# Performance work log

Measured on AMD Instinct MI355X. Metric: run time of the kernel, lower is better.

Reference implementation:

```python
import math
import jax
import jax.numpy as jnp
from jax import lax
import numpy as np

D_MODEL = 1024
BATCH = 8
SEQ = 8192
DEPTH = 2

GRID_W = 64
HEAD_DIM = 64
N_BRANCH = 4
BRANCH_W = 512
A_HEADS = 4
A_QK_W = A_HEADS * 2 * HEAD_DIM
A_V_W = A_HEADS * 2 * HEAD_DIM
B_PATTERNS = ((128, 1), (512, 4), (2048, 16))
B_HEADS = 8
B_QBLOCK = 64
B_W = B_HEADS * HEAD_DIM
C_HEADS = 8
C_W = C_HEADS * HEAD_DIM
NA_KH = 8
NA_KW = 16
NA_COLBLOCK = 16
NA_COLSPAN = 32
D_HEADS = 8
D_KV_HEADS = 2
D_Q_W = D_HEADS * HEAD_DIM
D_KV_W = D_KV_HEADS * HEAD_DIM
ROPE_THETA = 10000.0
Q_BLOCK = 128
D_FF = 4 * D_MODEL
GATE_W = N_BRANCH * D_MODEL
IN_W = 2 * A_QK_W + A_V_W + 3 * B_W * 3 + 3 * C_W + D_Q_W + 2 * D_KV_W + GATE_W
EPS = 1e-6
NEG_INF = -1e30
F32 = jnp.float32


def rms_norm(x, g):
    xf = x.astype(F32)
    y = xf * lax.rsqrt(jnp.mean(xf * xf, axis=-1, keepdims=True) + EPS)
    return (y * g.astype(F32)).astype(x.dtype)


def alibi_slopes(n):
    return jnp.asarray(np.array([2.0 ** (-8.0 * (i + 1) / n) for i in range(n)], dtype=np.float32))


def split_cols(x, sizes):
    points, acc = [], 0
    for s in sizes[:-1]:
        acc += s
        points.append(acc)
    return jnp.split(x, points, axis=-1)


def diff_attention(q, k, v, lam, subln_g, out_scale):
    B_, S, H = q.shape[:3]
    nb = S // Q_BLOCK
    slopes = alibi_slopes(H)
    pos = jnp.arange(S)
    scale = HEAD_DIM ** -0.5
    qb = q.reshape(B_, nb, Q_BLOCK, H, 2, HEAD_DIM).transpose(1, 0, 2, 3, 4, 5)

    def block(args):
        i, qi = args
        tq = i * Q_BLOCK + jnp.arange(Q_BLOCK)
        dist = jnp.abs(tq[:, None] - pos[None, :]).astype(F32)
        bias = -slopes[:, None, None] * dist[None]
        s = jnp.einsum('bqhcd,bshcd->bhcqs', qi, k, preferred_element_type=F32) * scale
        p = jax.nn.softmax(s + bias[None, :, None], axis=-1)
        a = p[:, :, 0] - lam * p[:, :, 1]
        return jnp.einsum('bhqs,bshe->bqhe', a.astype(v.dtype), v)

    o = lax.map(block, (jnp.arange(nb), qb))
    o = o.transpose(1, 0, 2, 3, 4).reshape(B_, S, H, 2 * HEAD_DIM)
    o = rms_norm(o, subln_g) * out_scale
    return o.reshape(B_, S, H * 2 * HEAD_DIM)


def dilated_pattern(q, k, v, dil, radius, slopes):
    B_, S, H, Dh = q.shape
    L = S // dil
    nb = -(-L // B_QBLOCK)
    Lp = nb * B_QBLOCK
    pad = Lp - L

    def to_sub(x):
        return x.reshape(B_, L, dil, H, Dh).transpose(0, 2, 1, 3, 4)

    qs = jnp.pad(to_sub(q), ((0, 0), (0, 0), (0, pad), (0, 0), (0, 0)))
    ks = jnp.pad(to_sub(k), ((0, 0), (0, 0), (radius, pad + radius), (0, 0), (0, 0)))
    vs = jnp.pad(to_sub(v), ((0, 0), (0, 0), (radius, pad + radius), (0, 0), (0, 0)))
    span = B_QBLOCK + 2 * radius
    kidx = jnp.arange(nb)[:, None] * B_QBLOCK + jnp.arange(span)[None, :]
    kb = ks[:, :, kidx]
    vb = vs[:, :, kidx]
    qb = qs.reshape(B_, dil, nb, B_QBLOCK, H, Dh)
    qpos = jnp.arange(Lp).reshape(nb, B_QBLOCK)
    kpos = kidx - radius
    rel = kpos[:, None, :] - qpos[:, :, None]
    valid = (jnp.abs(rel) <= radius) & (kpos[:, None, :] >= 0) & (kpos[:, None, :] < L)
    dist = (jnp.abs(rel) * dil).astype(F32)
    bias = -slopes[None, :, None, None] * dist[:, None]
    s = jnp.einsum('bjnqhd,bjnkhd->bjnhqk', qb, kb, preferred_element_type=F32) * (Dh ** -0.5) + bias
    s = jnp.where(valid[:, None], s, NEG_INF)
    m = jnp.max(s, axis=-1)
    p = jnp.exp(s - m[..., None])
    den = jnp.sum(p, axis=-1)
    o = jnp.einsum('bjnhqk,bjnkhd->bjnqhd', p.astype(v.dtype), vb, preferred_element_type=F32)
    o = o / den.transpose(0, 1, 2, 4, 3)[..., None]
    o = o.reshape(B_, dil, Lp, H, Dh)[:, :, :L].transpose(0, 2, 1, 3, 4).reshape(B_, S, H, Dh)

    def back(t):
        t = t.transpose(0, 1, 2, 4, 3).reshape(B_, dil, Lp, H)[:, :, :L]
        return t.transpose(0, 2, 1, 3).reshape(B_, S, H)

    return o, back(m), back(den)


def dilated_mixture(b_qkv):
    B_, S = b_qkv.shape[:2]
    slopes = alibi_slopes(B_HEADS)
    outs, ms, dens = [], [], []
    for g, (window, dil) in enumerate(B_PATTERNS):
        o, m, den = dilated_pattern(b_qkv[:, :, g, 0], b_qkv[:, :, g, 1], b_qkv[:, :, g, 2],
                                    dil, window // (2 * dil), slopes)
        outs.append(o)
        ms.append(m)
        dens.append(den)
    m_star = jnp.max(jnp.stack(ms), axis=0)
    ws = [d * jnp.exp(m - m_star) for d, m in zip(dens, ms)]
    num = ws[0][..., None] * outs[0]
    tot = ws[0]
    for w, o in zip(ws[1:], outs[1:]):
        num = num + w[..., None] * o
        tot = tot + w
    out = num / tot[..., None]
    return out.astype(b_qkv.dtype).reshape(B_, S, B_W)


def neighbourhood_attention(q, k, v, rpb):
    B_, S, H, Dh = q.shape
    rows = S // GRID_W
    kh = min(NA_KH, rows)
    ncb = GRID_W // NA_COLBLOCK
    K = kh * NA_COLSPAN
    qg = q.reshape(B_, rows, GRID_W, H, Dh)
    kg = k.reshape(B_, rows, GRID_W, H, Dh)
    vg = v.reshape(B_, rows, GRID_W, H, Dh)
    qcol = jnp.arange(GRID_W).reshape(ncb, NA_COLBLOCK)
    qstart = jnp.clip(qcol - NA_KW // 2, 0, GRID_W - NA_KW)
    kstart = jnp.clip(jnp.arange(ncb) * NA_COLBLOCK - NA_KW // 2, 0, GRID_W - NA_COLSPAN)
    kcol = kstart[:, None] + jnp.arange(NA_COLSPAN)[None, :]
    col_ok = (kcol[:, None, :] >= qstart[:, :, None]) & (kcol[:, None, :] < qstart[:, :, None] + NA_KW)
    mask = jnp.broadcast_to(col_ok[:, :, None, :], (ncb, NA_COLBLOCK, kh, NA_COLSPAN)).reshape(ncb, NA_COLBLOCK, K)
    col_idx = jnp.clip(kcol[:, None, :] - qcol[:, :, None] + NA_KW - 1, 0, 2 * NA_KW - 2)

    def row_fn(r):
        rs = jnp.clip(r - kh // 2, 0, rows - kh)
        kr = lax.dynamic_slice_in_dim(kg, rs, kh, axis=1)[:, :, kcol]
        vr = lax.dynamic_slice_in_dim(vg, rs, kh, axis=1)[:, :, kcol]
        kr = kr.transpose(0, 2, 1, 3, 4, 5).reshape(B_, ncb, K, H, Dh)
        vr = vr.transpose(0, 2, 1, 3, 4, 5).reshape(B_, ncb, K, H, Dh)
        qr = lax.dynamic_index_in_dim(qg, r, axis=1, keepdims=False).reshape(B_, ncb, NA_COLBLOCK, H, Dh)
        row_idx = rs + jnp.arange(kh) - r + NA_KH - 1
        bias = rpb[:, row_idx[None, None, :, None], col_idx[:, :, None, :]]
        bias = bias.reshape(H, ncb, NA_COLBLOCK, K).astype(F32)
        s = jnp.einsum('bcqhd,bckhd->bhcqk', qr, kr, preferred_element_type=F32) * (Dh ** -0.5) + bias[None]
        s = jnp.where(mask[None, None], s, NEG_INF)
        p = jax.nn.softmax(s, axis=-1)
        o = jnp.einsum('bhcqk,bckhd->bcqhd', p.astype(vr.dtype), vr)
        return o.reshape(B_, GRID_W, H, Dh)

    o = lax.map(row_fn, jnp.arange(rows))
    return o.transpose(1, 0, 2, 3, 4).reshape(B_, S, H * Dh)


def _rotate(x, pos):
    n = x.shape[-1] // 2
    inv = ROPE_THETA ** (-jnp.arange(n, dtype=F32) / n)
    ang = pos.astype(F32)[:, None] * inv[None, :]
    cos = jnp.cos(ang)[None, :, None, :]
    sin = jnp.sin(ang)[None, :, None, :]
    x1, x2 = x[..., :n], x[..., n:]
    return jnp.concatenate([x1 * cos - x2 * sin, x2 * cos + x1 * sin], axis=-1)


def axial_rope(x, row_pos, col_pos):
    xf = x.astype(F32)
    half = x.shape[-1] // 2
    out = jnp.concatenate([_rotate(xf[..., :half], row_pos), _rotate(xf[..., half:], col_pos)], axis=-1)
    return out.astype(x.dtype)


def gqa_attention(q, k, v):
    B_, S, Hq, Dh = q.shape
    Hkv = k.shape[2]
    rep = Hq // Hkv
    nb = S // Q_BLOCK
    qb = q.reshape(B_, nb, Q_BLOCK, Hkv, rep, Dh).transpose(1, 0, 2, 3, 4, 5)

    def block(qi):
        s = jnp.einsum('bqgrd,bsgd->bgrqs', qi, k, preferred_element_type=F32) * (Dh ** -0.5)
        p = jax.nn.softmax(s, axis=-1)
        return jnp.einsum('bgrqs,bsgd->bqgrd', p.astype(v.dtype), v)

    o = lax.map(block, qb)
    return o.transpose(1, 0, 2, 3, 4, 5).reshape(B_, S, Hq * Dh)


def setup_inputs(seed: int = 0) -> dict:
    key = jax.random.key(seed)
    ks = jax.random.split(key, 14)

    def nrm(k, shape, scale):
        return scale * jax.random.normal(k, shape, F32)

    return {
        'x': nrm(ks[0], (BATCH, SEQ, D_MODEL), 1.0),
        'norm_mix': 1.0 + nrm(ks[1], (DEPTH, D_MODEL), 0.05),
        'w_in': nrm(ks[2], (DEPTH, D_MODEL, IN_W), D_MODEL ** -0.5),
        'b_gate': nrm(ks[3], (DEPTH, GATE_W), 0.1),
        'diff_lambda': nrm(ks[4], (DEPTH, 4, HEAD_DIM), 0.1),
        'diff_subln': 1.0 + nrm(ks[5], (DEPTH, 2 * HEAD_DIM), 0.05),
        'na_rpb': nrm(ks[6], (DEPTH, C_HEADS, 2 * NA_KH - 1, 2 * NA_KW - 1), 0.1),
        'qk_norm': 1.0 + nrm(ks[7], (DEPTH, 2, HEAD_DIM), 0.05),
        'w_branch': nrm(ks[8], (DEPTH, N_BRANCH, BRANCH_W, D_MODEL), BRANCH_W ** -0.5),
        'w_out': nrm(ks[9], (DEPTH, D_MODEL, D_MODEL), D_MODEL ** -0.5),
        'norm_ffn': 1.0 + nrm(ks[10], (DEPTH, D_MODEL), 0.05),
        'w_ff1': nrm(ks[11], (DEPTH, D_MODEL, D_FF), D_MODEL ** -0.5),
        'w_ff2': nrm(ks[12], (DEPTH, D_FF, D_MODEL), D_FF ** -0.5),
        'norm_final': 1.0 + nrm(ks[13], (D_MODEL,), 0.05),
    }


def reference(x, norm_mix, w_in, b_gate, diff_lambda, diff_subln, na_rpb, qk_norm, w_branch, w_out,
              norm_ffn, w_ff1, w_ff2, norm_final):
    B_, S, _ = x.shape
    pos = jnp.arange(S)
    row_pos = pos // GRID_W
    col_pos = pos % GRID_W
    sizes = [A_QK_W, A_QK_W, A_V_W, len(B_PATTERNS) * 3 * B_W, C_W, C_W, C_W, D_Q_W, D_KV_W, D_KV_W, GATE_W]
    for l in range(DEPTH):
        h = rms_norm(x, norm_mix[l])
        proj = jnp.einsum('bsd,de->bse', h, w_in[l])
        a_q, a_k, a_v, b_qkv, c_q, c_k, c_v, d_q, d_k, d_v, gate = split_cols(proj, sizes)

        lamp = diff_lambda[l].astype(F32)
        lam_init = 0.8 - 0.6 * math.exp(-0.3 * l)
        lam = jnp.exp(jnp.sum(lamp[0] * lamp[1])) - jnp.exp(jnp.sum(lamp[2] * lamp[3])) + lam_init
        y_a = diff_attention(a_q.reshape(B_, S, A_HEADS, 2, HEAD_DIM), a_k.reshape(B_, S, A_HEADS, 2, HEAD_DIM),
                             a_v.reshape(B_, S, A_HEADS, 2 * HEAD_DIM), lam, diff_subln[l], 1.0 - lam_init)

        y_b = dilated_mixture(b_qkv.reshape(B_, S, len(B_PATTERNS), 3, B_HEADS, HEAD_DIM))

        y_c = neighbourhood_attention(c_q.reshape(B_, S, C_HEADS, HEAD_DIM), c_k.reshape(B_, S, C_HEADS, HEAD_DIM),
                                      c_v.reshape(B_, S, C_HEADS, HEAD_DIM), na_rpb[l])

        qd = axial_rope(rms_norm(d_q.reshape(B_, S, D_HEADS, HEAD_DIM), qk_norm[l, 0]), row_pos, col_pos)
        kd = axial_rope(rms_norm(d_k.reshape(B_, S, D_KV_HEADS, HEAD_DIM), qk_norm[l, 1]), row_pos, col_pos)
        y_d = gqa_attention(qd, kd, d_v.reshape(B_, S, D_KV_HEADS, HEAD_DIM))

# ... rest of the reference not shown
```

## Files before the change

### kernel.hip

```cpp
#include <hip/hip_runtime.h>
#include <hip/hip_cooperative_groups.h>
#include <hip/hip_bf16.h>
#include <cstdio>
#include <cstdint>
#include <cmath>
namespace cg = cooperative_groups;

constexpr int BATCH = 8, SEQ = 8192, DM = 1024, NTOK = BATCH * SEQ, INW = 12544, DFF = 4096, DEPTH = 2;
constexpr int GB = 2, TG = GB * SEQ, NGRP = BATCH / GB;
constexpr float EPS = 1e-6f;
constexpr float LOG2E = 1.4426950408889634f;
constexpr float C2 = 0.125f * LOG2E;
constexpr int COL_AQ = 0, COL_AK = 512, COL_AV = 1024, COL_B = 1536, COL_CQ = 6144, COL_CK = 6656, COL_CV = 7168, COL_DQ = 7680, COL_DK = 8192, COL_DV = 8320, COL_GATE = 8448;
constexpr size_t MiB = 1u << 20;
constexpr size_t WS_WIN = 0, WS_WBR = 49 * MiB, WS_WOUT = 57 * MiB, WS_W1 = 61 * MiB, WS_W2 = 77 * MiB, WS_STAT = 93 * MiB, WS_H = 96 * MiB, WS_ATMP = 128 * MiB,
                 WS_BTMP = 160 * MiB, WS_Y = 208 * MiB, WS_MERGED = 272 * MiB, WS_Z = 304 * MiB, WS_PROJ = 432 * MiB, WS_NRM = 824 * MiB, WS_BAR = 824 * MiB + 512 * 1024, WS_END = 825 * MiB;
constexpr int LDS_BYTES = 147456, TAB_OFF = 131072, MISC_OFF = 147072;

#define LAS __attribute__((address_space(3)))
typedef unsigned short bf16_t;
typedef short bf16x8 __attribute__((ext_vector_type(8)));
typedef float f32x4 __attribute__((ext_vector_type(4)));
typedef unsigned u32x4 __attribute__((ext_vector_type(4)));
typedef unsigned u32x2 __attribute__((ext_vector_type(2)));
// ... 368 lines not shown
    } while (0)
  int t = 1;
  for (; t + 5 < NT; t += 2) {
    STEP(pB0, pB1, pA0, pA1, t, true, true, true);     WAIT_BAR(2); RESC(); ROT();
    STEP(pA0, pA1, pB0, pB1, t + 1, true, true, true); WAIT_BAR(2); RESC(); ROT();
  }
  #define ENDW(tt) do { if ((tt) + 3 < NT) { WAIT_BAR(2); } else if ((tt) + 2 < NT) { WAIT_BAR(1); } else { WAIT_BAR(0); } } while (0)
  for (; t + 1 < NT; t += 2) {
    STEP(pB0, pB1, pA0, pA1, t, (t + 3 < NT), (t + 1 < NT), (t + 1 < NT));         ENDW(t);     RESC(); ROT();
    STEP(pA0, pA1, pB0, pB1, t + 1, (t + 4 < NT), (t + 2 < NT), (t + 2 < NT));     ENDW(t + 1); RESC(); ROT();
  }
  STEP(pB0, pB1, pA0, pA1, NT - 1, false, false, false); RESC();
  { float sacc = pB0[0] + pB0[1]; _Pragma("unroll") for (int r = 2; r < 16; ++r) sacc += pB0[r]; _Pragma("unroll") for (int r = 0; r < 16; ++r) sacc += pB1[r]; l_reg += sacc;
    pw0 = (u32x4){PKW(pB0, 0), PKW(pB0, 2), PKW(pB0, 4), PKW(pB0, 6)}; pw1 = (u32x4){PKW(pB0, 8), PKW(pB0, 10), PKW(pB0, 12), PKW(pB0, 14)}; pw2 = (u32x4){PKW(pB1, 0), PKW(pB1, 2), PKW(pB1, 4), PKW(pB1, 6)}; pw3 = (u32x4){PKW(pB1, 8), PKW(pB1, 10), PKW(pB1, 12), PKW(pB1, 14)};
    SBAR(); pv(o, vb0 + sl_cur, PAF(0), PAF(1), PAF(2), PAF(3)); }
  #undef PKW
  #undef PAF
  #undef VFR
  #undef PIN
  #undef MX3
  #undef GAPA
  #undef GAPB
  #undef EX
  #undef VRD
  #undef KRD
  #undef STEP
  #undef ENDW
  { auto rr = __builtin_amdgcn_permlane32_swap(__float_as_uint(l_reg), __float_as_uint(l_reg), false, false); l_reg = __uint_as_float(rr[0]) + __uint_as_float(rr[1]); }
  if (MODE == MB) { if (hi == 0) { float* sp = A_.stat + (wid * QBLK + r32) * A_.ss; sp[0] = mhat; sp[1] = l_reg; } }
  if (hi == 0) wsf[32 + r32] = l_reg; asm volatile("s_waitcnt lgkmcnt(0)" ::: "memory");
  float rli[16];
  #pragma unroll
  for (int r = 0; r < 16; ++r) rli[r] = __builtin_amdgcn_rcpf(wsf[32 + crow(r, hi)]);
  bf16* Ow = A_.O + (wid * QBLK) * A_.os;
  { bf16* stg = (bf16*)(shm + LDS_OST) + wid * 2048;
    #pragma unroll
    for (int r = 0; r < 16; ++r) { const int orow = crow(r, hi);
      #pragma unroll
      for (int d0 = 0; d0 < 2; ++d0) stg[orow * 64 + d0 * 32 + r32] = __float2bfloat16(o[d0][r] * rli[r]); }
    asm volatile("s_waitcnt lgkmcnt(0)" ::: "memory");
    #pragma unroll
    for (int i = 0; i < 4; ++i) { const int row = i * 8 + (lane >> 3), ch = lane & 7; const u32x4 v = *(const u32x4*)(stg + row * 64 + ch * 8); *(u32x4*)(Ow + row * A_.os + ch * 8) = v; } }
  asm volatile("s_waitcnt lgkmcnt(0)\n\ts_barrier" ::: "memory");
  #undef DMA_K
  #undef DMA_V
  #undef TT
  #undef CMASK
  #undef CIN
  #undef NEGM_SET
  #undef START
  #undef RESC
  #undef ROT
}
#undef SBAR
#undef WAIT_BAR
}

__device__ __forceinline__ void transpose_item(const float* W, int K, int N, bf16_t* WT, LAS float* scr, int item, int lane) {
    const int nblk = N / 32, kb = item / nblk, nb = item % nblk, k0 = 64 * kb, n0 = 32 * nb;
#pragma unroll 8
    for (int i = 0; i < 32; ++i) { const int kk = 2 * i + (lane >> 5); scr[kk * 33 + (lane & 31)] = W[(size_t)(k0 + kk) * N + n0 + (lane & 31)]; }
    asm volatile("s_waitcnt lgkmcnt(0)" ::: "memory");
    const int c = lane & 7;
#pragma unroll
    for (int j = 0; j < 4; ++j) { const int n = (lane >> 3) + 8 * j; const LAS float* s = scr + (8 * c) * 33 + n;
        u32x4 o; o.x = pk2(s[0 * 33], s[1 * 33]); o.y = pk2(s[2 * 33], s[3 * 33]); o.z = pk2(s[4 * 33], s[5 * 33]); o.w = pk2(s[6 * 33], s[7 * 33]);
        *(u32x4*)(WT + (size_t)(n0 + n) * K + k0 + 8 * c) = o; }
    asm volatile("s_waitcnt lgkmcnt(0)" ::: "memory");
}
__device__ __forceinline__ void rms_row_bf16(const float* xrow, const float* g, bf16_t* orow, int lane) {
    const f32x4* xr = (const f32x4*)xrow + lane; const f32x4* gr = (const f32x4*)g + lane;
    f32x4 v[4]; float s = 0.f;
#pragma unroll
    for (int j = 0; j < 4; ++j) { v[j] = xr[64 * j]; s += (v[j].x * v[j].x + v[j].y * v[j].y) + (v[j].z * v[j].z + v[j].w * v[j].w); }
    const float rs = rsqrtf(wave_sum(s) * (1.f / DM) + EPS);
    u32x2* o8 = (u32x2*)orow + lane;
#pragma unroll
    for (int j = 0; j < 4; ++j) { const f32x4 gg = gr[64 * j]; u32x2 w; w.x = pk2(v[j].x * rs * gg.x, v[j].y * rs * gg.y); w.y = pk2(v[j].z * rs * gg.z, v[j].w * rs * gg.w); o8[64 * j] = w; }
}
__device__ __forceinline__ void sincos_red(float a, float& s, float& c) {
    const float q = rintf(a * 0.636619772367581f); const int iq = (int)q;
    float r = fmaf(q, -1.5703125f, a); r = fmaf(q, -4.837512969970703125e-4f, r); r = fmaf(q, -7.54978995489188216e-8f, r);
    const float r2 = r * r;
    const float sp = r + r * r2 * (-1.6666654611e-1f + r2 * (8.3321608736e-3f + r2 * (-1.9515295891e-4f)));
    const float cp = 1.0f - 0.5f * r2 + r2 * r2 * (4.166664568298827e-2f + r2 * (-1.388731625493765e-3f + r2 * 2.443315711809948e-5f));
    const int k = iq & 3;
    s = (k == 0) ? sp : (k == 1) ? cp : (k == 2) ? -sp : -cp;
    c = (k == 0) ? cp : (k == 1) ? -sp : (k == 2) ? -cp : sp;
}

#define XB_TMO      128
#define XB_XCNT(j)  (256  + 64 * (j))
#define XB_XSUB(j)  (1280 + 64 * (j))
#define XB_XGEN(j)  (2304 + 64 * (j))
#define XB_TOP      3328
#define XB_TOPGEN   3392
#define XCD_BAR_WORDS 3456
#define XB_SPIN_CAP (1u << 18)

__device__ __forceinline__ unsigned xb_ld(unsigned* p)              { return __hip_atomic_load(p, __ATOMIC_RELAXED, __HIP_MEMORY_SCOPE_AGENT); }
__device__ __forceinline__ unsigned xb_add(unsigned* p, unsigned v) { return __hip_atomic_fetch_add(p, v, __ATOMIC_RELAXED, __HIP_MEMORY_SCOPE_AGENT); }
__device__ __forceinline__ unsigned xb_xcc_id() { return (unsigned)__builtin_amdgcn_s_getreg((3 << 11) | 20) & 0xFu; }
#define XB_SPIN(cond, bar) do { unsigned _sp = 0; while (cond) { __builtin_amdgcn_s_sleep(1); \
    if ((++_sp & 255u) == 0u) { if (xb_ld(&(bar)[XB_TMO])) break; if (_sp > XB_SPIN_CAP) { atomicAdd(&(bar)[XB_TMO], 1u); break; } } } } while (0)

struct XcdBarrier {
// ... 116 lines not shown

    for (int l = 0; l < DEPTH; ++l) {
        const float lam_init = 0.8f - 0.6f * __expf(-0.3f * (float)l);
        float lam;
        { FRESH_LANE(); const float* lp = diff_lambda + l * 256; const float a = lp[lane] * lp[64 + lane], b = lp[128 + lane] * lp[192 + lane]; lam = expf(wave_sum(a)) - expf(wave_sum(b)) + lam_init; lam = __uint_as_float(__builtin_amdgcn_readfirstlane(__float_as_uint(lam))); }
        const float out_scale = 1.f - lam_init;
        { FRESH_LANE(); LAS float* tab = (LAS float*)(ldsl + TAB_OFF); for (int i = tid; i < 8 * 465; i += 512) tab[i] = na_rpb[l * 8 * 465 + i] * LOG2E; }
        __syncthreads();
        for (int grp = 0; grp < NGRP; ++grp) {
            const size_t tok0 = (size_t)grp * TG;
            const float* xsrc = (l == 0) ? x_in : xout;
            {
                pg8::Gemm g{H, WinT + (size_t)l * INW * DM, DM, DM, DM, 1 << 30, 0}; pg8::StaticOrder S; S.init(TG, INW, G, bx);
                if (bx == 0) { for (int i = tid0; i < 1024 + 16; i += 512) NRMQ[i] = 0u; }
                pg8::Epi<0> E{PROJ, nullptr, nullptr, b_gate + l * 4096, INW};
                pg8::gemm_phase(ldsl, g, S, E);
            }
            xcd_barrier(xbar);
            {
                FRESH_LANE();
                const float inv = exp2f(-(float)(lane & 15) * 0.8304820237218406f);
                const float gq = qk_norm[l * 128 + lane], gk = qk_norm[l * 128 + 64 + lane];
                const int per = (TG + NGW - 1) / NGW;
                float mq = 0.f, mk = 0.f; int cu = -1;
                for (int i = 0; i < per; ++i) {
                    const int m = gw * per + i; if (m >= TG) break;
                    if ((m >> 8) != cu) { if (cu >= 0 && (lane & 7) == 0) { atomicMax(NRMQ + cu * 8 + (lane >> 3), __float_as_uint(mq)); atomicMax(NRMK + (cu >> 5) * 8 + (lane >> 3), __float_as_uint(mk)); } cu = m >> 8; mq = 0.f; mk = 0.f; }
                    const int s = (int)((tok0 + m) % SEQ); const float pos = (float)((lane < 32) ? (s >> 6) : (s & 63));
                    float sn, cs; sincos_red(pos * inv, sn, cs);
                    { const bf16_t* ar = PROJ + (size_t)m * INW; const u32x4 qv = *(const u32x4*)(ar + COL_AQ + lane * 8), kv = *(const u32x4*)(ar + COL_AK + lane * 8);
                      float nq = 0.f, nk = 0.f;
#pragma unroll
                      for (int e = 0; e < 4; ++e) { nq += bflo(qv[e]) * bflo(qv[e]) + bfhi(qv[e]) * bfhi(qv[e]); nk += bflo(kv[e]) * bflo(kv[e]) + bfhi(kv[e]) * bfhi(kv[e]); }
                      nq += __shfl_xor(nq, 1); nk += __shfl_xor(nk, 1); nq += __shfl_xor(nq, 2); nk += __shfl_xor(nk, 2); nq += __shfl_xor(nq, 4); nk += __shfl_xor(nk, 4);
                      mq = fmaxf(mq, sqrtf(nq)); mk = fmaxf(mk, sqrtf(nk)); }
                    bf16_t* row = PROJ + (size_t)m * INW + COL_DQ;
#pragma unroll
                    for (int hd = 0; hd < 10; ++hd) {
                        const float v = __uint_as_float((unsigned)row[hd * 64 + lane] << 16);
                        const float rn = rsqrtf(wave_sum(v * v) * (1.f / 64.f) + EPS);
                        const float y = v * rn * (hd < 8 ? gq : gk);
                        const float p = __shfl_xor(y, 16);
                        float o = ((lane >> 4) & 1) ? (y * cs + p * sn) : (y * cs - p * sn);
                        if (hd < 8) o *= C2;
                        row[hd * 64 + lane] = (bf16_t)f2bf(o);
                    }
                }
                if (cu >= 0 && (lane & 7) == 0) { atomicMax(NRMQ + cu * 8 + (lane >> 3), __float_as_uint(mq)); atomicMax(NRMK + (cu >> 5) * 8 + (lane >> 3), __float_as_uint(mk)); }
            }
            xcd_barrier(xbar);
            {
                using namespace attn_body;
                char* shm = (char*)lds;
                for (int u = vcu; u < GB * 24 * 32; u += G) {
                    const int si = u >> 8, sx = (u >> 5) & 7, qb = u & 31; int bb, k;
                    if (si < 4) { const int j = si * 8 + sx; bb = j >> 4; k = 8 + (j & 15); } else { bb = sx >> 2; k = (si - 4) * 4 + (sx & 3); }
                    const size_t tb = (size_t)bb * SEQ;
                    AttnArgs a{}; a.qs = INW; a.ks = INW; a.NT = 128; a.tlo = 0; a.thi = 127;
                    if (k < 16) { const int hh = k >> 2, comp = (k >> 1) & 1, vh = k & 1;
                        a.Q = (const bf16*)(PROJ + (tb + qb * 256) * INW + COL_AQ + hh * 128 + comp * 64); a.K = (const bf16*)(PROJ + tb * INW + COL_AK + hh * 128 + comp * 64);
                        a.V = (const bf16*)(PROJ + tb * INW + COL_AV + hh * 128 + vh * 64); a.O = (bf16*)(ATMP + (tb + qb * 256) * 1024 + (hh * 2 + comp) * 128 + vh * 64); a.os = 1024;
                        a.s2 = exp2f(-2.f * (float)(hh + 1)) * LOG2E;
                        const float Bs = __uint_as_float(NRMQ[(bb * 32 + qb) * 8 + hh * 2 + comp]) * __uint_as_float(NRMK[bb * 8 + hh * 2 + comp]) * 1.02f + 0.25f;
                        const float dlim = fminf((150.f + 2.f * Bs) / a.s2, 1.0e6f), q0f = (float)(qb * 256);
                        int tlo = max(0, (int)floorf((q0f - 63.f - dlim) * (1.f / 64.f))), thi = min(127, (int)ceilf((q0f + 255.f + dlim) * (1.f / 64.f)));
                        if (((thi - tlo + 1) & 1) != 0) { if (tlo > 0) --tlo; else ++thi; }
                        tlo = __builtin_amdgcn_readfirstlane(tlo); thi = __builtin_amdgcn_readfirstlane(thi);
                        a.K += (size_t)tlo * 64 * INW; a.V += (size_t)tlo * 64 * INW; a.q0 = qb * 256 - 64 * tlo; a.NT = thi - tlo + 1;
                        attn_unit<MA, 8>(a, shm);
                    } else { const int h = k - 16;
                        a.Q = (const bf16*)(PROJ + (tb + qb * 256) * INW + COL_DQ + h * 64); a.K = (const bf16*)(PROJ + tb * INW + COL_DK + (h >> 2) * 64);
                        a.V = (const bf16*)(PROJ + tb * INW + COL_DV + (h >> 2) * 64); a.O = (bf16*)(Y + (tb + qb * 256) * 2048 + 1536 + h * 64); a.os = 2048;
                        attn_unit<MD, 8>(a, shm);
                    }
                }
                for (int u = vcu; u < GB * 24 * 32; u += G) {
                    const int sg = u >> 5, blk = u & 31, bb = sg / 24, k = sg % 24, gp = k >> 3, h = k & 7, dsh = 2 * gp, dil = 1 << dsh;
                    const int nblk = 32 >> dsh, res = blk / nblk, i0 = (blk % nblk) * 256, L = SEQ >> dsh;
                    const long tq = (long)bb * SEQ + res + (long)i0 * dil, tk = (long)bb * SEQ + res + (long)(i0 - 64) * dil;
                    AttnArgs a{}; a.qs = dil * INW; a.ks = dil * INW; a.os = dil * 1536; a.NT = 6; a.tlo = (i0 == 0) ? 1 : 0; a.thi = (i0 + 256 == L) ? 4 : 5;
                    const int cq = COL_B + gp * 1536 + h * 64;
                    a.Q = (const bf16*)(PROJ + tq * INW + cq); a.K = (const bf16*)(PROJ + tk * INW + cq + 512); a.V = (const bf16*)(PROJ + tk * INW + cq + 1024);
                    a.O = (bf16*)(BTMP + tq * 1536 + gp * 512 + h * 64);
                    a.s2 = exp2f(-(float)(h + 1)) * (float)dil * LOG2E; a.stat = STAT + (tq * 24 + gp * 8 + h) * 2; a.ss = dil * 48;
                    attn_unit<MB, 8>(a, shm);
                }
                for (int u = vcu; u < GB * 8 * 32; u += G) {
                    const int sg = u >> 5, qb = u & 31, bb = sg >> 3, h = sg & 7, r0 = 4 * qb, kb = min(max(r0 - 4, 0), 116); const size_t tb = (size_t)bb * SEQ;
                    AttnArgs a{}; a.qs = INW; a.ks = INW; a.os = 2048; a.NT = 12; a.tlo = 0; a.thi = 11; a.q0 = r0; a.kb = kb;
                    a.Q = (const bf16*)(PROJ + (tb + r0 * 64) * INW + COL_CQ + h * 64); a.K = (const bf16*)(PROJ + (tb + kb * 64) * INW + COL_CK + h * 64);
                    a.V = (const bf16*)(PROJ + (tb + kb * 64) * INW + COL_CV + h * 64); a.O = (bf16*)(Y + (tb + r0 * 64) * 2048 + 1024 + h * 64);
                    a.tab = (lds_fptr)((lds_cptr)shm + TAB_OFF) + h * 465;
                    attn_unit<MC, 8>(a, shm);
                }
            }
            xcd_barrier(xbar);
            {
                FRESH_LANE();
                const float g0 = diff_subln[l * 128 + 2 * lane], g1 = diff_subln[l * 128 + 2 * lane + 1];
                for (int m = gw; m < TG; m += NGW) {
                    const unsigned* at = (const unsigned*)(ATMP + (size_t)m * 1024); unsigned* yr = (unsigned*)(Y + (size_t)m * 2048);
#pragma unroll
                    for (int hh = 0; hh < 4; ++hh) {
                        const unsigned w0 = at[(hh * 2) * 64 + lane], w1 = at[(hh * 2 + 1) * 64 + lane];
                        const float d0 = bflo(w0) - lam * bflo(w1), d1 = bfhi(w0) - lam * bfhi(w1);
                        const float rn = rsqrtf(wave_sum(d0 * d0 + d1 * d1) * (1.f / 128.f) + EPS) * out_scale;
                        yr[hh * 64 + lane] = pk2(d0 * rn * g0, d1 * rn * g1);
                    }
                    const int h = lane >> 3, d8 = (lane & 7) * 8;
                    const float* st = STAT + (size_t)m * 48 + h * 2;
                    const float m0 = st[0], l0 = st[1], m1 = st[16], l1 = st[17], m2 = st[32], l2 = st[33];
                    const float ms = fmaxf(m0, fmaxf(m1, m2));
                    const float w0 = l0 * exp2f(m0 - ms), w1 = l1 * exp2f(m1 - ms), w2 = l2 * exp2f(m2 - ms); const float inv = 1.f / (w0 + w1 + w2);
                    const bf16_t* bt = BTMP + (size_t)m * 1536 + h * 64 + d8;
                    const u32x4 a0 = *(const u32x4*)bt, a1 = *(const u32x4*)(bt + 512), a2 = *(const u32x4*)(bt + 1024);
                    u32x4 o;
#pragma unroll
                    for (int e = 0; e < 4; ++e) { const float lo = (w0 * bflo(a0[e]) + w1 * bflo(a1[e]) + w2 * bflo(a2[e])) * inv, hi = (w0 * bfhi(a0[e]) + w1 * bfhi(a1[e]) + w2 * bfhi(a2[e])) * inv; o[e] = pk2(lo, hi); }
                    *(u32x4*)(Y + (size_t)m * 2048 + 512 + h * 64 + d8) = o;
                }
            }
            xcd_barrier(xbar);
            {
                pg8::Gemm g{Y, WbrT + (size_t)l * 4096 * 512, 2048, 512, 512, 4, 512}; pg8::StaticOrder S; S.init(TG, 4096, G, bx);
                pg8::Epi<1> E{Z, nullptr, nullptr, nullptr, 4096};
                pg8::gemm_phase(ldsl, g, S, E);
// ... 112 lines not shown
```

Baseline: 16.03 ms.

## Fuse diff-attention V halves into 128-wide unit and add atomic work queue

Adds a diff-attention kernel variant that processes both 64-wide V halves in one pass over K, so QK^T scores and softmax are computed once instead of twice per (head, component). Replaces the static strided work loop for mixer A and D attention with per-XCD atomic work counters that CUs drain dynamically, starting on different queues. This halves mixer-A QK work and aims to balance uneven windowed-unit lengths. In exchange it uses more accumulator registers (four 32x32 outputs) and extra LDS, adds atomic and barrier overhead per unit, and depends on counters being zeroed per layer and group.

```diff
diff --git a/kernel.hip b/kernel.hip
--- a/kernel.hip
+++ b/kernel.hip
@@ -444,6 +444,181 @@
   #undef RESC
   #undef ROT
 }
+
+constexpr int L8_K = 0, L8_V = 3 * 8192, L8_WS = L8_V + 3 * 16384, L8_QO = L8_WS + 2048, L8_END = L8_QO + 8 * 4096;
+template <int THRL> __device__ __forceinline__ void attn_unit128(const AttnArgs& A_, char* shm) {
+  int tid_ = threadIdx.x; asm volatile("" : "+v"(tid_));
+  const int tid = tid_, lane = tid & 63, r32 = lane & 31, hi = lane >> 5; const int wid = __builtin_amdgcn_readfirstlane(tid >> 6);
+  const bf16* Qw = A_.Q + (wid * QBLK) * A_.qs;
+  const unsigned lds0 = (unsigned)(uintptr_t)shm;
+  float* wsf = (float*)(shm + L8_WS) + wid * 64;
+  const int ks = A_.ks;
+  const bf16* ksrc = A_.K + (lane * ks + wid * 8);
+  const bf16* vsrc = A_.V + ((16 * (wid & 3) + (lane >> 2)) * ks + (wid >> 2) * 32 + (lane & 3) * 8);
+  const unsigned kdst = lds0 + L8_K + wid * 1024, vdst = lds0 + L8_V + wid * 1024;
+  #define DMA_K(t, slot) glds16(ksrc + (int)(t) * KVBLK * ks, (unsigned)__builtin_amdgcn_readfirstlane(kdst + (slot)))
+  #define DMA_V(t, slot) do { glds16(vsrc + (int)(t) * KVBLK * ks, (unsigned)__builtin_amdgcn_readfirstlane(vdst + 2 * (slot))); \
+                              glds16(vsrc + (int)(t) * KVBLK * ks + 64, (unsigned)__builtin_amdgcn_readfirstlane(vdst + 2 * (slot) + 8192)); } while (0)
+  const int vb0 = (int)(lds0 + L8_V) + ((lane >> 4) & 1) * 32 + (lane & 3) * 8 + (4 * hi + ((lane & 15) >> 2)) * 64;
+  const char* Kbase = shm + L8_K; bf16x8 kf[8];
+  const lds_cptr shm3 = (lds_cptr)shm; const lds_cptr kp0 = shm3 + L8_K + hi * 1024 + r32 * 16; const lds_cptr vp0 = shm3 + L8_V + ((lane >> 4) & 1) * 32 + (lane & 3) * 8 + (4 * hi + ((lane & 15) >> 2)) * 64;
+  const lds_cptr qst = shm3 + L8_QO + wid * 4096 + lane * 16;
+  const int NT = A_.NT;
+  DMA_K(0, 0); DMA_V(0, 0); DMA_K(1, SLOTB);
+  { bf16x8 qr[4];
+    #pragma unroll
+    for (int d0 = 0; d0 < 4; ++d0) qr[d0] = *reinterpret_cast<const bf16x8*>(&Qw[r32 * A_.qs + d0 * 16 + hi * 8]);
+    #pragma unroll
+    for (int d0 = 0; d0 < 4; ++d0) *(LAS bf16x8*)(shm3 + L8_QO + wid * 4096 + lane * 16 + d0 * 1024) = qr[d0]; }
+  #define QLD(d0) (*(const LAS bf16x8*)(qst + (d0) * 1024))
+  float mhat = 0.f, l_reg = 0.f; f32x16 o[4]; o[0] = f32x16{}; o[1] = f32x16{}; o[2] = f32x16{}; o[3] = f32x16{};
+  const int qrel = wid * QBLK + r32;
+  #define NB(tn) ({ float nb_ = -mhat; const int wlo_ = A_.q0 + wid * QBLK, sd_ = (64 * (tn) + 63 < wlo_) ? 1 : ((64 * (tn) > wlo_ + 31) ? -1 : 0); \
+      if (sd_ != 0) nb_ = fmaf(-(float)sd_ * A_.s2, (float)(A_.q0 + qrel - 64 * (tn) - 4 * hi), nb_); nb_; })
+  #define CMASK(P0, P1, t) score_hook<MA>(P0, P1, (t), A_, qrel, hi, wid, r32, mhat)
+  bool resc = false;
+  #define RESC() do { if (resc) { asm volatile("s_waitcnt lgkmcnt(0)" ::: "memory"); \
+      _Pragma("unroll") for (int d_ = 0; d_ < 4; ++d_) _Pragma("unroll") for (int r = 0; r < 16; ++r) o[d_][r] *= wsf[crow(r, hi)]; } } while (0)
+  f32x16 pA0, pA1, pB0, pB1;
+  int sl_prev = 0, sl_cur = 0, sl_next = SLOTB;
+  #define ROT() do { sl_prev = sl_cur; sl_cur = sl_next; sl_next = (sl_next == (NSLOT - 1) * SLOTB) ? 0 : sl_next + SLOTB; } while (0)
+  DMA_K(2, 2 * SLOTB);
+  WAIT_BAR(4);
+  { f32x16 cin; const float nb0 = NB(0);
+    #pragma unroll
+    for (int r = 0; r < 16; ++r) cin[r] = nb0;
+    bf16x8 qr[4];
+    #pragma unroll
+    for (int d0 = 0; d0 < 4; ++d0) qr[d0] = QLD(d0);
+    qkt(pA0, pA1, Kbase, qr, cin, r32, hi); }
+  asm volatile("s_nop 15\n\ts_nop 7" : "+v"(pA0), "+v"(pA1)); CMASK(pA0, pA1, 0);
+  { const float rm = rowmax(pA0, pA1); mhat = fadd_s(mhat, rm);
+    #pragma unroll
+    for (int r = 0; r < 16; ++r) { pA0[r] = fsub_s(pA0[r], rm); pA1[r] = fsub_s(pA1[r], rm); }
+    #pragma unroll
+    for (int r = 0; r < 16; ++r) pA0[r] = __builtin_amdgcn_exp2f(pA0[r]);
+    #pragma unroll
+    for (int r = 0; r < 16; ++r) pA1[r] = __builtin_amdgcn_exp2f(pA1[r]); }
+  WAIT_BAR(0);
+  DMA_K(3, 0); DMA_V(1, SLOTB);
+  ROT();
+  kload8(kf, kp0 + sl_cur);
+  WAIT_BAR(3);
+  u32x4 pw0, pw1, pw2, pw3;
+  #define PKW(P, B) cvtpk_s(P[B], P[B + 1])
+  #define PAF(k) __builtin_bit_cast(bf16x8, pw##k)
+  #define VFR(i) (bf16x8){vlo[i][0], vlo[i][1], vlo[i][2], vlo[i][3], vhi[i][0], vhi[i][1], vhi[i][2], vhi[i][3]}
+  #define WFR(i) (bf16x8){wlo[i][0], wlo[i][1], wlo[i][2], wlo[i][3], whi[i][0], whi[i][1], whi[i][2], whi[i][3]}
+  #define PIN(x) asm volatile("" : "+v"(x))
+  #define MX3(a, b, c) __builtin_fmaxf(__builtin_fmaxf((a), (b)), (c))
+  #define GAPA(MF, A0, A1, A2, A3, W0, W1, PW) do { MF; sacc += A0; sacc += A1; sacc += A2; sacc += A3; PIN(sacc); W0; W1; PIN(PW); SBAR(); } while (0)
+  #define EX(v) __builtin_amdgcn_exp2f(v)
+  #define GAPB(MF, X, B) do { MF; X[B] = EX(X[B]); X[B + 1] = EX(X[B + 1]); PIN(X); SBAR(); } while (0)
+  #define VRD(i) do { vlo[i] = vtr(vp_ + (((i) >> 2) * 4096 + ((i) & 3) * 1024)); vhi[i] = vtr(vp_ + (((i) >> 2) * 4096 + ((i) & 3) * 1024 + 512)); } while (0)
+  #define VRD2(i) do { wlo[i] = vtr(vp_ + (8192 + ((i) >> 2) * 4096 + ((i) & 3) * 1024)); whi[i] = vtr(vp_ + (8192 + ((i) >> 2) * 4096 + ((i) & 3) * 1024 + 512)); SBAR(); } while (0)
+  #define KRD(G, j) do { if (G) { kload2(kf, kp0 + sl_next, j); SBAR(); } } while (0)
+  #define FOFF(j) (((((j) & 1) + 2 * ((j) >> 3)) * 4096) + ((((j) >> 1) & 3) * 1024))
+  #define FRD(j) do { fl[j] = vtr(vp_ + FOFF(j)); fh[j] = vtr(vp_ + FOFF(j) + 512); SBAR(); } while (0)
+  #define FFR(j) (bf16x8){fl[j][0], fl[j][1], fl[j][2], fl[j][3], fh[j][0], fh[j][1], fh[j][2], fh[j][3]}
+  #define STEP(C0, C1, P0, P1, t, GK, GV, GL) do { SBAR(); \
+    const lds_cptr vp_ = vp0 + 2 * sl_prev; s16x4 fl[16], fh[16]; \
+    { const float nb_t = NB(t); _Pragma("unroll") for (int r = 0; r < 16; ++r) { C0[r] = nb_t; C1[r] = nb_t; } } \
+    bf16x8 q0_ = QLD(0), q1_ = QLD(1); SBAR(); float sacc = (P0[0] + P0[1]); \
+    GAPA(C0 = __builtin_amdgcn_mfma_f32_32x32x16_bf16(kf[0], q0_, C0, 0, 0, 0), P0[2], P0[3], P0[4], P0[5],     pw0[0] = PKW(P0, 0), pw0[1] = PKW(P0, 2), pw0); \
+    GAPA(C1 = __builtin_amdgcn_mfma_f32_32x32x16_bf16(kf[1], q0_, C1, 0, 0, 0), P0[6], P0[7], P0[8], P0[9],     pw0[2] = PKW(P0, 4), pw0[3] = PKW(P0, 6), pw0); \
+    q0_ = QLD(2); SBAR(); \
+    GAPA(C0 = __builtin_amdgcn_mfma_f32_32x32x16_bf16(kf[2], q1_, C0, 0, 0, 0),   P0[10], P0[11], P0[12], P0[13], pw1[0] = PKW(P0, 8), pw1[1] = PKW(P0, 10), pw1); \
+    GAPA(C1 = __builtin_amdgcn_mfma_f32_32x32x16_bf16(kf[3], q1_, C1, 0, 0, 0),   P0[14], P0[15], P1[0], P1[1],   pw1[2] = PKW(P0, 12), pw1[3] = PKW(P0, 14), pw1); \
+    q1_ = QLD(3); SBAR(); \
+    GAPA(C0 = __builtin_amdgcn_mfma_f32_32x32x16_bf16(kf[4], q0_, C0, 0, 0, 0),   P1[2], P1[3], P1[4], P1[5],     pw2[0] = PKW(P1, 0), pw2[1] = PKW(P1, 2), pw2); \
+    GAPA(C1 = __builtin_amdgcn_mfma_f32_32x32x16_bf16(kf[5], q0_, C1, 0, 0, 0),   P1[6], P1[7], P1[8], P1[9],     pw2[2] = PKW(P1, 4), pw2[3] = PKW(P1, 6), pw2); \
+    GAPA(C0 = __builtin_amdgcn_mfma_f32_32x32x16_bf16(kf[6], q1_, C0, 0, 0, 0),   P1[10], P1[11], P1[12], P1[13], pw3[0] = PKW(P1, 8), pw3[1] = PKW(P1, 10), pw3); \
+    GAPA(C1 = __builtin_amdgcn_mfma_f32_32x32x16_bf16(kf[7], q1_, C1, 0, 0, 0),   P1[14], P1[15], 0.f, 0.f,       pw3[2] = PKW(P1, 12), pw3[3] = PKW(P1, 14), pw3); \
+    l_reg += sacc; \
+    if (GK) { DMA_K((t) + 3, sl_cur); } if (GV) { DMA_V((t) + 1, sl_next); } \
+    FRD(0); FRD(1); FRD(2); \
+    CMASK(C0, C1, t); \
+    { float a = MX3(C0[0], C0[1], C1[0]), b = MX3(C0[2], C0[3], C1[1]); a = MX3(a, C1[2], C1[3]); \
+      _Pragma("unroll") for (int r = 4; r < 16; r += 4) { a = MX3(a, C0[r], C0[r + 1]); b = MX3(b, C0[r + 2], C0[r + 3]); a = MX3(a, C1[r], C1[r + 1]); b = MX3(b, C1[r + 2], C1[r + 3]); } \
+      float rm = __builtin_fmaxf(a, b); { auto rr = __builtin_amdgcn_permlane32_swap(__float_as_uint(rm), __float_as_uint(rm), false, false); rm = __builtin_fmaxf(__uint_as_float(rr[0]), __uint_as_float(rr[1])); } \
+      resc = false; \
+      if (__builtin_expect(__any(rm > (float)THRL), 0)) { const float dl = __builtin_fmaxf(rm, 0.f); mhat += dl; \
+        _Pragma("unroll") for (int r = 0; r < 16; ++r) { C0[r] -= dl; C1[r] -= dl; } \
+        const float f = __builtin_amdgcn_exp2f(-dl); l_reg *= f; if (hi == 0) wsf[r32] = f; resc = true; } } \
+    SBAR(); \
+    GAPB(o[0] = __builtin_amdgcn_mfma_f32_32x32x16_bf16(PAF(0), FFR(0), o[0], 0, 0, 0), C0, 0);   FRD(3); \
+    GAPB(o[1] = __builtin_amdgcn_mfma_f32_32x32x16_bf16(PAF(0), FFR(1), o[1], 0, 0, 0), C0, 2);   FRD(4); \
+    GAPB(o[0] = __builtin_amdgcn_mfma_f32_32x32x16_bf16(PAF(1), FFR(2), o[0], 0, 0, 0), C0, 4);   FRD(5); \
+    GAPB(o[1] = __builtin_amdgcn_mfma_f32_32x32x16_bf16(PAF(1), FFR(3), o[1], 0, 0, 0), C0, 6);   FRD(6); \
+    GAPB(o[0] = __builtin_amdgcn_mfma_f32_32x32x16_bf16(PAF(2), FFR(4), o[0], 0, 0, 0), C0, 8);   FRD(7); \
+    GAPB(o[1] = __builtin_amdgcn_mfma_f32_32x32x16_bf16(PAF(2), FFR(5), o[1], 0, 0, 0), C0, 10);  FRD(8); \
+    GAPB(o[0] = __builtin_amdgcn_mfma_f32_32x32x16_bf16(PAF(3), FFR(6), o[0], 0, 0, 0), C0, 12);  FRD(9); \
+    GAPB(o[1] = __builtin_amdgcn_mfma_f32_32x32x16_bf16(PAF(3), FFR(7), o[1], 0, 0, 0), C0, 14);  FRD(10); \
+    KRD(GL, 0); GAPB(o[2] = __builtin_amdgcn_mfma_f32_32x32x16_bf16(PAF(0), FFR(8), o[2], 0, 0, 0), C1, 0);   FRD(11); \
+    KRD(GL, 1); GAPB(o[3] = __builtin_amdgcn_mfma_f32_32x32x16_bf16(PAF(0), FFR(9), o[3], 0, 0, 0), C1, 2);   FRD(12); \
+    KRD(GL, 2); GAPB(o[2] = __builtin_amdgcn_mfma_f32_32x32x16_bf16(PAF(1), FFR(10), o[2], 0, 0, 0), C1, 4);  FRD(13); \
+    KRD(GL, 3); GAPB(o[3] = __builtin_amdgcn_mfma_f32_32x32x16_bf16(PAF(1), FFR(11), o[3], 0, 0, 0), C1, 6);  FRD(14); \
+    GAPB(o[2] = __builtin_amdgcn_mfma_f32_32x32x16_bf16(PAF(2), FFR(12), o[2], 0, 0, 0), C1, 8);  FRD(15); \
+    GAPB(o[3] = __builtin_amdgcn_mfma_f32_32x32x16_bf16(PAF(2), FFR(13), o[3], 0, 0, 0), C1, 10); \
+    GAPB(o[2] = __builtin_amdgcn_mfma_f32_32x32x16_bf16(PAF(3), FFR(14), o[2], 0, 0, 0), C1, 12); \
+    GAPB(o[3] = __builtin_amdgcn_mfma_f32_32x32x16_bf16(PAF(3), FFR(15), o[3], 0, 0, 0), C1, 14); \
+    } while (0)
+  int t = 1;
+  for (; t + 5 < NT; t += 2) {
+    STEP(pB0, pB1, pA0, pA1, t, true, true, true);     WAIT_BAR(3); RESC(); ROT();
+    STEP(pA0, pA1, pB0, pB1, t + 1, true, true, true); WAIT_BAR(3); RESC(); ROT();
+  }
+  #define ENDW(tt) do { if ((tt) + 3 < NT) { WAIT_BAR(3); } else if ((tt) + 2 < NT) { WAIT_BAR(2); } else { WAIT_BAR(0); } } while (0)
+  for (; t + 1 < NT; t += 2) {
+    STEP(pB0, pB1, pA0, pA1, t, (t + 3 < NT), (t + 1 < NT), (t + 1 < NT));         ENDW(t);     RESC(); ROT();
+    STEP(pA0, pA1, pB0, pB1, t + 1, (t + 4 < NT), (t + 2 < NT), (t + 2 < NT));     ENDW(t + 1); RESC(); ROT();
+  }
+  STEP(pB0, pB1, pA0, pA1, NT - 1, false, false, false); RESC();
+  { float sacc = pB0[0] + pB0[1]; _Pragma("unroll") for (int r = 2; r < 16; ++r) sacc += pB0[r]; _Pragma("unroll") for (int r = 0; r < 16; ++r) sacc += pB1[r]; l_reg += sacc;
+    pw0 = (u32x4){PKW(pB0, 0), PKW(pB0, 2), PKW(pB0, 4), PKW(pB0, 6)}; pw1 = (u32x4){PKW(pB0, 8), PKW(pB0, 10), PKW(pB0, 12), PKW(pB0, 14)}; pw2 = (u32x4){PKW(pB1, 0), PKW(pB1, 2), PKW(pB1, 4), PKW(pB1, 6)}; pw3 = (u32x4){PKW(pB1, 8), PKW(pB1, 10), PKW(pB1, 12), PKW(pB1, 14)};
+    SBAR(); pv(o, vb0 + 2 * sl_cur, PAF(0), PAF(1), PAF(2), PAF(3)); pv(o + 2, vb0 + 2 * sl_cur + 8192, PAF(0), PAF(1), PAF(2), PAF(3)); }
+  #undef PKW
+  #undef PAF
+  #undef VFR
+  #undef WFR
+  #undef PIN
+  #undef MX3
+  #undef GAPA
+  #undef GAPB
+  #undef EX
+  #undef VRD
+  #undef FOFF
+  #undef FRD
+  #undef FFR
+  #undef KRD
+  #undef STEP
+  #undef ENDW
+  { auto rr = __builtin_amdgcn_permlane32_swap(__float_as_uint(l_reg), __float_as_uint(l_reg), false, false); l_reg = __uint_as_float(rr[0]) + __uint_as_float(rr[1]); }
+  if (hi == 0) wsf[32 + r32] = l_reg; asm volatile("s_waitcnt lgkmcnt(0)" ::: "memory");
+  float rli[16];
+  #pragma unroll
+  for (int r = 0; r < 16; ++r) rli[r] = __builtin_amdgcn_rcpf(wsf[32 + crow(r, hi)]);
+  bf16* Ow = A_.O + (wid * QBLK) * A_.os;
+  { bf16* stg = (bf16*)(shm + L8_QO) + wid * 2048;
+    #pragma unroll
+    for (int hv = 0; hv < 2; ++hv) {
+      #pragma unroll
+      for (int r = 0; r < 16; ++r) { const int orow = crow(r, hi);
+        #pragma unroll
+        for (int d0 = 0; d0 < 2; ++d0) stg[orow * 64 + d0 * 32 + r32] = __float2bfloat16(o[2 * hv + d0][r] * rli[r]); }
+      asm volatile("s_waitcnt lgkmcnt(0)" ::: "memory");
+      #pragma unroll
+      for (int i = 0; i < 4; ++i) { const int row = i * 8 + (lane >> 3), ch = lane & 7; const u32x4 v = *(const u32x4*)(stg + row * 64 + ch * 8); *(u32x4*)(Ow + row * A_.os + hv * 64 + ch * 8) = v; }
+      asm volatile("s_waitcnt lgkmcnt(0)" ::: "memory"); } }
+  asm volatile("s_waitcnt lgkmcnt(0)\n\ts_barrier" ::: "memory");
+  #undef DMA_K
+  #undef DMA_V
+  #undef QLD
+  #undef NB
+  #undef CMASK
+  #undef RESC
+  #undef ROT
+}
 #undef SBAR
 #undef WAIT_BAR
 }
@@ -666,26 +841,36 @@
             {
                 using namespace attn_body;
                 char* shm = (char*)lds;
-                for (int u = vcu; u < GB * 24 * 32; u += G) {
-                    const int si = u >> 8, sx = (u >> 5) & 7, qb = u & 31; int bb, k;
-                    if (si < 4) { const int j = si * 8 + sx; bb = j >> 4; k = 8 + (j & 15); } else { bb = sx >> 2; k = (si - 4) * 4 + (sx & 3); }
-                    const size_t tb = (size_t)bb * SEQ;
-                    AttnArgs a{}; a.qs = INW; a.ks = INW; a.NT = 128; a.tlo = 0; a.thi = 127;
-                    if (k < 16) { const int hh = k >> 2, comp = (k >> 1) & 1, vh = k & 1;
-                        a.Q = (const bf16*)(PROJ + (tb + qb * 256) * INW + COL_AQ + hh * 128 + comp * 64); a.K = (const bf16*)(PROJ + tb * INW + COL_AK + hh * 128 + comp * 64);
-                        a.V = (const bf16*)(PROJ + tb * INW + COL_AV + hh * 128 + vh * 64); a.O = (bf16*)(ATMP + (tb + qb * 256) * 1024 + (hh * 2 + comp) * 128 + vh * 64); a.os = 1024;
-                        a.s2 = exp2f(-2.f * (float)(hh + 1)) * LOG2E;
-                        const float Bs = __uint_as_float(NRMQ[(bb * 32 + qb) * 8 + hh * 2 + comp]) * __uint_as_float(NRMK[bb * 8 + hh * 2 + comp]) * 1.02f + 0.25f;
-                        const float dlim = fminf((150.f + 2.f * Bs) / a.s2, 1.0e6f), q0f = (float)(qb * 256);
-                        int tlo = max(0, (int)floorf((q0f - 63.f - dlim) * (1.f / 64.f))), thi = min(127, (int)ceilf((q0f + 255.f + dlim) * (1.f / 64.f)));
-                        if (((thi - tlo + 1) & 1) != 0) { if (tlo > 0) --tlo; else ++thi; }
-                        tlo = __builtin_amdgcn_readfirstlane(tlo); thi = __builtin_amdgcn_readfirstlane(thi);
-                        a.K += (size_t)tlo * 64 * INW; a.V += (size_t)tlo * 64 * INW; a.q0 = qb * 256 - 64 * tlo; a.NT = thi - tlo + 1;
-                        attn_unit<MA, 8>(a, shm);
-                    } else { const int h = k - 16;
-                        a.Q = (const bf16*)(PROJ + (tb + qb * 256) * INW + COL_DQ + h * 64); a.K = (const bf16*)(PROJ + tb * INW + COL_DK + (h >> 2) * 64);
-                        a.V = (const bf16*)(PROJ + tb * INW + COL_DV + (h >> 2) * 64); a.O = (bf16*)(Y + (tb + qb * 256) * 2048 + 1536 + h * 64); a.os = 2048;
-                        attn_unit<MD, 8>(a, shm);
+                {
+                    unsigned* qctr = (unsigned*)(ws + WS_BAR) + 3584 + (l * NGRP + grp) * 8;
+                    volatile LAS unsigned* slot = (volatile LAS unsigned*)(ldsl + MISC_OFF + 32);
+                    const int myx = (G % 8 == 0) ? (vcu / (G / 8)) : 0;
+                    for (int qq = 0; qq < 8; ++qq) {
+                        const int sx = (myx + qq) & 7;
+                        for (;;) {
+                            if (tid0 == 0) *slot = atomicAdd(qctr + sx, 1u);
+                            __syncthreads();
+                            const int j = (int)*slot;
+                            __syncthreads();
+                            if (j >= 128) break;
+                            const int qb = j & 31; AttnArgs a{}; a.qs = INW; a.ks = INW; a.NT = 128; a.tlo = 0; a.thi = 127;
+                            if (j >= 32 && j < 96) { const int ds = 2 * sx + ((j - 32) >> 5), bb = ds >> 3, h = ds & 7; const size_t tb = (size_t)bb * SEQ;
+                                a.Q = (const bf16*)(PROJ + (tb + qb * 256) * INW + COL_DQ + h * 64); a.K = (const bf16*)(PROJ + tb * INW + COL_DK + (h >> 2) * 64);
+                                a.V = (const bf16*)(PROJ + tb * INW + COL_DV + (h >> 2) * 64); a.O = (bf16*)(Y + (tb + qb * 256) * 2048 + 1536 + h * 64); a.os = 2048;
+                                attn_unit<MD, 8>(a, shm);
+                            } else { const int bb = sx >> 2, hh = ((j < 32) ? 2 : 0) + ((sx >> 1) & 1), comp = sx & 1; const size_t tb = (size_t)bb * SEQ;
+                                a.Q = (const bf16*)(PROJ + (tb + qb * 256) * INW + COL_AQ + hh * 128 + comp * 64); a.K = (const bf16*)(PROJ + tb * INW + COL_AK + hh * 128 + comp * 64);
+                                a.V = (const bf16*)(PROJ + tb * INW + COL_AV + hh * 128); a.O = (bf16*)(ATMP + (tb + qb * 256) * 1024 + (hh * 2 + comp) * 128); a.os = 1024;
+                                a.s2 = exp2f(-2.f * (float)(hh + 1)) * LOG2E;
+                                const float Bs = __uint_as_float(NRMQ[(bb * 32 + qb) * 8 + hh * 2 + comp]) * __uint_as_float(NRMK[bb * 8 + hh * 2 + comp]) * 1.02f + 0.25f;
+                                const float dlim = fminf((150.f + 2.f * Bs) / a.s2, 1.0e6f), q0f = (float)(qb * 256);
+                                int tlo = max(0, (int)floorf((q0f - 63.f - dlim) * (1.f / 64.f))), thi = min(127, (int)ceilf((q0f + 255.f + dlim) * (1.f / 64.f)));
+                                if (((thi - tlo + 1) & 1) != 0) { if (tlo > 0) --tlo; else ++thi; }
+                                tlo = __builtin_amdgcn_readfirstlane(tlo); thi = __builtin_amdgcn_readfirstlane(thi);
+                                a.K += (size_t)tlo * 64 * INW; a.V += (size_t)tlo * 64 * INW; a.q0 = qb * 256 - 64 * tlo; a.NT = thi - tlo + 1;
+                                attn_unit128<8>(a, shm);
+                            }
+                        }
                     }
                 }
                 for (int u = vcu; u < GB * 24 * 32; u += G) {
```

After: 14.90 ms. -7.0%, faster.
